# Performance work log

Hardware: AMD Instinct MI355X
Metric: run time of the kernel (lower is better)

The kernel has to match this reference:

```python
import jax, jax.numpy as jnp
from jax import lax
import numpy as np

D_MODEL = 1024
BATCH = 8
SEQ = 2048
DEPTH = 4

GRID_W = 64
CTX_LEN = 256
HEAD_DIM = 64
ROPE_THETA = 10000.0
EPS = 1e-6
Q_BLOCK = 128

GLA_HEADS = D_MODEL // 128
GLA_DK = 32
GLA_DV = 64
GLA_RANK = 16
GLA_TAU = 16.0
GLA_CHUNK = 64
GLA_QK_W = GLA_HEADS * GLA_DK
GLA_V_W = GLA_HEADS * GLA_DV
B_HEADS = D_MODEL // 128
B_KV_HEADS = 2
C_HEADS = D_MODEL // HEAD_DIM
C_KV_HEADS = 2
WINDOW = 128
FFN_HIDDEN = -(-8 * D_MODEL // (3 * 256)) * 256

EVEN_WIDTHS = (GLA_QK_W, GLA_QK_W, GLA_V_W, GLA_V_W, GLA_RANK, GLA_RANK,
               B_HEADS * HEAD_DIM, B_KV_HEADS * HEAD_DIM, B_KV_HEADS * HEAD_DIM)
EVEN_IN = sum(EVEN_WIDTHS)
EVEN_MIX = GLA_V_W + B_HEADS * HEAD_DIM
ODD_WIDTHS = (C_HEADS * HEAD_DIM, C_KV_HEADS * HEAD_DIM, C_KV_HEADS * HEAD_DIM)
ODD_IN = sum(ODD_WIDTHS)
ODD_MIX = C_HEADS * HEAD_DIM
N_EVEN = (DEPTH + 1) // 2
N_ODD = DEPTH // 2


def rms_norm(x, g):
    xf = x.astype(jnp.float32)
    y = xf * lax.rsqrt(jnp.mean(xf * xf, axis=-1, keepdims=True) + EPS)
    return y.astype(x.dtype) * g


def modulate(h, shift, scale):
    return h * (1 + scale) + shift


def split_cols(t, widths):
    idx = np.cumsum(np.array(widths))[:-1].tolist()
    return jnp.split(t, idx, axis=-1)


def heads(t, n_heads):
    return t.reshape(t.shape[0], t.shape[1], n_heads, -1)


def rope_tables(n_tokens, dtype):
    rows = n_tokens // GRID_W
    r, cidx = jnp.meshgrid(jnp.arange(rows), jnp.arange(GRID_W), indexing="ij")
    row = r.reshape(-1).astype(jnp.float32)
    col = cidx.reshape(-1).astype(jnp.float32)
    half = HEAD_DIM // 2
    inv = ROPE_THETA ** (-jnp.arange(0, half, 2, dtype=jnp.float32) / half)
    ang_r = row[:, None] * inv[None]
    ang_c = col[:, None] * inv[None]
    ang = jnp.concatenate([ang_r, ang_r, ang_c, ang_c], axis=-1)
    return jnp.cos(ang)[:, None, :].astype(dtype), jnp.sin(ang)[:, None, :].astype(dtype)


def apply_rope(x, cos, sin):
    q = HEAD_DIM // 4
    x0, x1, x2, x3 = x[..., :q], x[..., q:2 * q], x[..., 2 * q:3 * q], x[..., 3 * q:]
    rot = jnp.concatenate([-x1, x0, -x3, x2], axis=-1)
    return x * cos + rot * sin


def gla_chunk_scan(q, k, v, gk, s0):
    bn, L, H, _ = q.shape
    dv = v.shape[-1]
    nc = L // GLA_CHUNK

    def to_chunks(t):
        return t.astype(jnp.float32).reshape(bn, nc, GLA_CHUNK, H, t.shape[-1]).transpose(1, 0, 3, 2, 4)

    lower = jnp.tril(jnp.ones((GLA_CHUNK, GLA_CHUNK), dtype=bool))

    def step(S, inp):
        qc, kc, vc, gc = inp
        b = jnp.cumsum(gc, axis=2)
        o_inter = jnp.einsum("bhik,bhkv->bhiv", qc * jnp.exp(b), S)
        diff = jnp.where(lower[:, :, None], b[:, :, :, None, :] - b[:, :, None, :, :], -jnp.inf)
        A = jnp.einsum("bhik,bhjk,bhijk->bhij", qc, kc, jnp.exp(diff))
        o_intra = jnp.einsum("bhij,bhjv->bhiv", A, vc)
        b_last = b[:, :, -1]
        S = S * jnp.exp(b_last)[..., None] + jnp.einsum(
            "bhjk,bhjv->bhkv", kc * jnp.exp(b_last[:, :, None] - b), vc)
        return S, o_intra + o_inter

    S, o = lax.scan(step, s0, (to_chunks(q), to_chunks(k), to_chunks(v), to_chunks(gk)))
    o = o.transpose(1, 0, 3, 2, 4).reshape(bn, L, H, dv)
    return o, S


def dense_block_attention(q, k, v):
    bn, L, H, D = q.shape
    hkv = k.shape[2]
    nb = L // Q_BLOCK
    qb = q.reshape(bn, nb, Q_BLOCK, hkv, H // hkv, D).transpose(1, 0, 2, 3, 4, 5)
    scale = D ** -0.5

    def one(qblk):
        s = jnp.einsum("bqhgd,bkhd->bhgqk", qblk, k).astype(jnp.float32) * scale
        p = jax.nn.softmax(s, axis=-1).astype(v.dtype)
        return jnp.einsum("bhgqk,bkhd->bqhgd", p, v)

    o = lax.map(one, qb)
    return o.transpose(1, 0, 2, 3, 4, 5).reshape(bn, L, H * D)


def window_sink_attention(q, k, v, kc, vc, sink):
    bn, L, H, D = q.shape
    hkv = k.shape[2]
    g = H // hkv
    nb = L // Q_BLOCK
    band = Q_BLOCK + 2 * WINDOW
    pad = ((0, 0), (WINDOW, WINDOW), (0, 0), (0, 0))
    kp, vp = jnp.pad(k, pad), jnp.pad(v, pad)
    qb = q.reshape(bn, nb, Q_BLOCK, hkv, g, D).transpose(1, 0, 2, 3, 4, 5)
    sink_l = sink.reshape(hkv, g).astype(jnp.float32)
    scale = D ** -0.5
    s_ctx_len = kc.shape[1]

    def one(args):
        n, qblk = args
        start = n * Q_BLOCK
        kb = lax.dynamic_slice_in_dim(kp, start, band, axis=1)
        vb = lax.dynamic_slice_in_dim(vp, start, band, axis=1)
        qpos = start + jnp.arange(Q_BLOCK)
        kpos = start - WINDOW + jnp.arange(band)
        valid = (jnp.abs(qpos[:, None] - kpos[None, :]) <= WINDOW) & (kpos >= 0)[None] & (kpos < L)[None]
        s_loc = jnp.einsum("bqhgd,bkhd->bhgqk", qblk, kb).astype(jnp.float32) * scale
        s_loc = jnp.where(valid, s_loc, -jnp.inf)
        s_ctx = jnp.einsum("bqhgd,bkhd->bhgqk", qblk, kc).astype(jnp.float32) * scale
        s_sink = jnp.broadcast_to(sink_l[None, :, :, None, None], s_loc.shape[:-1] + (1,))
        p = jax.nn.softmax(jnp.concatenate([s_loc, s_ctx, s_sink], axis=-1), axis=-1).astype(v.dtype)
        return (jnp.einsum("bhgqk,bkhd->bqhgd", p[..., :band], vb)
                + jnp.einsum("bhgqk,bkhd->bqhgd", p[..., band:band + s_ctx_len], vc))

    o = lax.map(one, (jnp.arange(nb), qb))
    return o.transpose(1, 0, 2, 3, 4, 5).reshape(bn, L, H * D)


def ctx_sink_attention(q, k, v, sink):
    bn, Lc, H, D = q.shape
    hkv = k.shape[2]
    g = H // hkv
    qg = q.reshape(bn, Lc, hkv, g, D)
    s = jnp.einsum("bqhgd,bkhd->bhgqk", qg, k).astype(jnp.float32) * D ** -0.5
    s_sink = jnp.broadcast_to(sink.reshape(hkv, g).astype(jnp.float32)[None, :, :, None, None], s.shape[:-1] + (1,))
    p = jax.nn.softmax(jnp.concatenate([s, s_sink], axis=-1), axis=-1)[..., :Lc].astype(v.dtype)
    return jnp.einsum("bhgqk,bkhd->bqhgd", p, v).reshape(bn, Lc, H * D)


def even_mixer(hx, hc, w_in, w_out, gk_w, gk_b, gla_g, qn_g, kn_g, cos, sin, with_ctx):
    def project(h):
        gq, gkk, gv, gg, lr_f, lr_b, bq, bk, bv = split_cols(h @ w_in, EVEN_WIDTHS)
        dec_f = jax.nn.log_sigmoid((lr_f @ gk_w[0] + gk_b[0]).astype(jnp.float32)) / GLA_TAU
        dec_b = jax.nn.log_sigmoid((lr_b @ gk_w[1] + gk_b[1]).astype(jnp.float32)) / GLA_TAU
        gla = (heads(gq, GLA_HEADS) * GLA_DK ** -0.5, heads(gkk, GLA_HEADS), heads(gv, GLA_HEADS),
               gg, heads(dec_f, GLA_HEADS), heads(dec_b, GLA_HEADS))
        att = (rms_norm(heads(bq, B_HEADS), qn_g), rms_norm(heads(bk, B_KV_HEADS), kn_g), heads(bv, B_KV_HEADS))
        return gla, att

    (qx, kx, vx, gx, dfx, dbx), (aqx, akx, avx) = project(hx)
    (qc, kc, vc, gc, dfc, dbc), (aqc, akc, avc) = project(hc)

    def flip(t):
        return t[:, ::-1]

    s0 = jnp.zeros((hc.shape[0], GLA_HEADS, GLA_DK, GLA_DV), jnp.float32)
    ocf, s_f = gla_chunk_scan(qc, kc, vc, dfc, s0)
    ocb, s_b = gla_chunk_scan(flip(qc), flip(kc), flip(vc), flip(dbc), s0)
    oxf, _ = gla_chunk_scan(qx, kx, vx, dfx, s_f)
    oxb, _ = gla_chunk_scan(flip(qx), flip(kx), flip(vx), flip(dbx), s_b)

    def gla_out(o, gate):
        o = rms_norm(o.astype(gate.dtype), gla_g) * jax.nn.silu(heads(gate, GLA_HEADS))
        return o.reshape(o.shape[0], o.shape[1], GLA_V_W)

    aqx, akx = apply_rope(aqx, cos, sin), apply_rope(akx, cos, sin)
    k_all = jnp.concatenate([akx, akc], axis=1)
    v_all = jnp.concatenate([avx, avc], axis=1)
    ax = dense_block_attention(aqx, k_all, v_all)
    ox = jnp.concatenate([gla_out(oxf + flip(oxb), gx), ax], axis=-1) @ w_out
    if not with_ctx:
        return ox, None
    ac = dense_block_attention(aqc, akc, avc)
    oc = jnp.concatenate([gla_out(ocf + flip(ocb), gc), ac], axis=-1) @ w_out
    return ox, oc


def odd_mixer(hx, hc, w_in, w_out, sink, cos, sin, with_ctx):
    qx, kx, vx = split_cols(hx @ w_in, ODD_WIDTHS)
    qc, kc, vc = split_cols(hc @ w_in, ODD_WIDTHS)
    qx = apply_rope(heads(qx, C_HEADS), cos, sin)
    kx = apply_rope(heads(kx, C_KV_HEADS), cos, sin)
    vx = heads(vx, C_KV_HEADS)
    qc, kc, vc = heads(qc, C_HEADS), heads(kc, C_KV_HEADS), heads(vc, C_KV_HEADS)
    ox = window_sink_attention(qx, kx, vx, kc, vc, sink) @ w_out
    if not with_ctx:
        return ox, None
    oc = ctx_sink_attention(qc, kc, vc, sink) @ w_out
    return ox, oc


def swiglu(h, w1, w3, w2):
    return (jax.nn.silu(h @ w1) * (h @ w3)) @ w2


def setup_inputs(seed: int = 0) -> dict:
    key = jax.random.key(seed)
    ks = jax.random.split(key, 24)

    def nrm(k, shape, scale):
        return jax.random.normal(k, shape, jnp.float32) * scale

    def gain(k, shape):
        return 1.0 + nrm(k, shape, 0.02)

    D = D_MODEL
    return {
        "x": nrm(ks[0], (BATCH, SEQ, D), 1.0),
        "c": nrm(ks[1], (BATCH, D), 1.0),
        "ctx": nrm(ks[2], (BATCH, CTX_LEN, D), 1.0),
        "c_ctx": nrm(ks[3], (D,), 1.0),
        "ada_w": nrm(ks[4], (DEPTH, D, 6 * D), D ** -0.5),
        "ada_b": nrm(ks[5], (DEPTH, 6 * D), 0.02),
        "norm1_g": gain(ks[6], (DEPTH, D)),
        "norm2_g": gain(ks[7], (DEPTH, D)),
        "ffn_w1": nrm(ks[8], (DEPTH, D, FFN_HIDDEN), D ** -0.5),
        "ffn_w3": nrm(ks[9], (DEPTH, D, FFN_HIDDEN), D ** -0.5),
        "ffn_w2": nrm(ks[10], (DEPTH, FFN_HIDDEN, D), FFN_HIDDEN ** -0.5),
        "mixab_w_in": nrm(ks[11], (N_EVEN, D, EVEN_IN), D ** -0.5),
        "mixab_w_out": nrm(ks[12], (N_EVEN, EVEN_MIX, D), EVEN_MIX ** -0.5),
        "gla_gk_w": nrm(ks[13], (N_EVEN, 2, GLA_RANK, GLA_QK_W), GLA_RANK ** -0.5),
        "gla_gk_b": nrm(ks[14], (N_EVEN, 2, GLA_QK_W), 0.02),
        "gla_norm_g": gain(ks[15], (N_EVEN, GLA_DV)),
        "attn_qnorm_g": gain(ks[16], (N_EVEN, HEAD_DIM)),
        "attn_knorm_g": gain(ks[17], (N_EVEN, HEAD_DIM)),
        "win_w_in": nrm(ks[18], (N_ODD, D, ODD_IN), D ** -0.5),
        "win_w_out": nrm(ks[19], (N_ODD, ODD_MIX, D), ODD_MIX ** -0.5),
        "win_sink": nrm(ks[20], (N_ODD, C_HEADS), 0.5),
        "final_g": gain(ks[21], (D,)),
    }


def reference(x, c, ctx, c_ctx, ada_w, ada_b, norm1_g, norm2_g, ffn_w1, ffn_w3, ffn_w2,
              mixab_w_in, mixab_w_out, gla_gk_w, gla_gk_b, gla_norm_g, attn_qnorm_g, attn_knorm_g,
              win_w_in, win_w_out, win_sink, final_g):
    n_tokens = x.shape[1]
    cos, sin = rope_tables(n_tokens, x.dtype)
    sc = jax.nn.silu(c)
    scc = jax.nn.silu(c_ctx)[None]
    xc = ctx
# ... rest of the reference not shown
```

## Files before the change

### kernel.hip

```cpp
#define GLAC_GATE_EARLY 1
#define RESID_VIA_LDS 1
#define MK_PER_PHASE 0
#define KSPLIT_DOWN 4
#include <hip/hip_runtime.h>
#include <hip/hip_bf16.h>
#include <cstdio>
#include <cstdint>
#include <cmath>
namespace cfg {
constexpr int D = 1024, NB = 8, SEQ = 2048, CTX = 256, RB = SEQ + CTX  , M = NB * RB  , FFH = 2816;
constexpr int LDE = 2560  , LDO = 1280, DEPTH = 4;
constexpr float EPS = 1e-6f, LOG2E = 1.4426950408889634f, C2 = 0.125f * 1.4426950408889634f;
constexpr int E_GQ = 0, E_GK = 256, E_GV = 512, E_GG = 1024, E_BQ = 1536, E_BK = 2048, E_BV = 2176, E_LR = 2304;
constexpr int O_Q = 0, O_K = 1024, O_V = 1152;
}
__device__ __forceinline__ int olane() { int l; asm volatile("v_mbcnt_lo_u32_b32 %0, -1, 0\n\tv_mbcnt_hi_u32_b32 %0, -1, %0" : "=v"(l)); return l; }
__device__ __forceinline__ int obid() { int b = blockIdx.x; asm volatile("" : "+s"(b)); return b; }
__device__ __forceinline__ int ogrid() { int g = gridDim.x; asm volatile("" : "+s"(g)); return g; }
namespace xl {
template <int CTRL> __device__ __forceinline__ float dpp_mov(float v) { return __builtin_bit_cast(float, __builtin_amdgcn_update_dpp(0, __builtin_bit_cast(int, v), CTRL, 0xf, 0xf, false)); }
__device__ __forceinline__ float xor1(float v) { return dpp_mov<0xB1>(v); }
__device__ __forceinline__ float xor2(float v) { return dpp_mov<0x4E>(v); }
__device__ __forceinline__ float xor16(float v) { return __builtin_bit_cast(float, __builtin_amdgcn_ds_swizzle(__builtin_bit_cast(int, v), 0x401F)); }
__device__ __forceinline__ float add_xor32(float v) { const unsigned u = __builtin_bit_cast(unsigned, v); auto r = __builtin_amdgcn_permlane32_swap(u, u, false, false); return __builtin_bit_cast(float, (unsigned)r[0]) + __builtin_bit_cast(float, (unsigned)r[1]); }
__device__ __forceinline__ float sum8(float v) { v += xor1(v); v += xor2(v); v += dpp_mov<0x141>(v); return v; }
__device__ __forceinline__ float sum16(float v) { v = sum8(v); v += dpp_mov<0x140>(v); return v; }
__device__ __forceinline__ float sum64(float v) { v = sum16(v);
    const int i = __builtin_bit_cast(int, v);
    return (__builtin_bit_cast(float, __builtin_amdgcn_readlane(i, 0)) + __builtin_bit_cast(float, __builtin_amdgcn_readlane(i, 16))) + (__builtin_bit_cast(float, __builtin_amdgcn_readlane(i, 32)) + __builtin_bit_cast(float, __builtin_amdgcn_readlane(i, 48))); }
}
namespace fwpost { struct Ctx; __device__ __forceinline__ void run(const Ctx& c, int pm, int pn, int tid); }
namespace pg8 {
#define PG8_LAS __attribute__((address_space(3)))
typedef unsigned short bf16_t;
typedef short bf16x8 __attribute__((ext_vector_type(8)));
typedef float f32x4 __attribute__((ext_vector_type(4)));
typedef unsigned u32x4 __attribute__((ext_vector_type(4)));
constexpr int BM = 256, BK = 64, HALF = 128, HTB = HALF * BK * 2  , STAGE_BYTES = 8 * HTB, NXCD = 8, WGM = 8;

__host__ __device__ __forceinline__ int lds_byte(int r, int c) { const int st = (r >> 4) * 2 + (c >> 5), rr = r & 15, cc = c & 31, ob = rr * 64 + cc * 2; return st * 1024 + (ob ^ (((ob >> 9) & 1) << 5)); }
__host__ __device__ __forceinline__ void stage_rc(int b, int& R, int& C) { const int st = b / 1024, sb = b % 1024, swz = sb ^ (((sb >> 9) & 1) << 5); R = (st >> 1) * 16 + swz / 64; C = (st & 1) * 32 + (swz % 64) / 2; }
__host__ __device__ __forceinline__ int perm32(int rho) { const int n = rho >> 4, i = rho & 15; return 8 * (i >> 2) + 4 * n + (i & 3); }

struct Unit { int pm, pn; int kt0, nkt, sp, sl, ul, ord; int rl; };
struct Gemm { const bf16_t* A; const bf16_t* Bt; int M, N, K; float* slab; unsigned* cnt; };

struct StaticOrder {
    int nM, nN, nwg, G, c;
    __host__ __device__ void init(int M, int N, int G_, int c_) { nM = M / BM; nN = N / BM; nwg = nM * nN; G = G_; c = c_; }
    __host__ __device__ bool next(int i, Unit& u) const { return at((long)i * G + c, u); }
    __host__ __device__ bool at(const long L, Unit& u) const {
        if (L >= nwg) return false;
        int wgid = (int)L; { const int q = nwg / NXCD, r = nwg % NXCD, xcd = wgid % NXCD, off = wgid / NXCD; wgid = (xcd < r ? xcd * (q + 1) : r * (q + 1) + (xcd - r) * q) + off; }
// ... 90 lines not shown
        const u32x2 w = *(const u32x2*)(xin_b + m * 1024 + col);
        const f32x4 xn = up4(w[0], w[1]) + *(const f32x4*)(gate_base + 6144 * bk + col) * v;
        *(u32x2*)(xout_b + m * 1024 + col) = (u32x2){cvt_pk_bf16(xn[0], xn[1]), cvt_pk_bf16(xn[2], xn[3])};
        if (emit) {
            const f32x4 gv = *(const f32x4*)(ngain + col) * (*(const f32x4*)(nscale_base + 6144 * bk + col) + 1.f), xg = xn * gv;
            *(u32x2*)(XG + m * 1024 + col) = (u32x2){cvt_pk_bf16(xg[0], xg[1]), cvt_pk_bf16(xg[2], xg[3])};
            float ss = (xn[0] * xn[0] + xn[1] * xn[1]) + (xn[2] * xn[2] + xn[3] * xn[3]);
            ss = xl::sum64(ss);
            if (c < 16) SQ[m * 16 + u.pn * 4 + (c >> 2)] = (c == 0) ? ss : 0.f;
        }
    }
    __device__ __forceinline__ void operator()(const f32x4 (&acc)[2][2][4][2], const Unit& u, int wr, int wc, int fr_in, int fq_in) const {
        int fr = fr_in, fq = fq_in; asm volatile("" : "+v"(fr), "+v"(fq));
        const int bk = batch_kind(u.pm);
        const int col0 = u.pn * BM + wc * 32 + 8 * fq;
        const bf16_t* xib = xin_b + (size_t)u.pm * BM * 1024 + col0; bf16_t* xob = xout_b + (size_t)u.pm * BM * 1024 + col0;
        const float* gate = gate_base + 6144 * bk + col0;
        f32x4 gv[2][2], nv[2][2];
#pragma unroll
        for (int bj = 0; bj < 2; ++bj)
#pragma unroll
            for (int n = 0; n < 2; ++n) { gv[bj][n] = *(const f32x4*)(gate + bj * HALF + n * 4);
                if (emit) nv[bj][n] = *(const f32x4*)(ngain + col0 + bj * HALF + n * 4) * (*(const f32x4*)(nscale_base + 6144 * bk + col0 + bj * HALF + n * 4) + 1.f); }
        bf16_t* xg = XG + (size_t)u.pm * BM * 1024 + col0; float* sq = SQ + (size_t)u.pm * BM * 16 + u.pn * 4 + wc;
        u32x4 x7[2]; x7[0] = (u32x4){0u, 0u, 0u, 0u}; x7[1] = x7[0];
        if (RESID_LDS && u.rl) {
#pragma unroll
            for (int bj = 0; bj < 2; ++bj) x7[bj] = *(const u32x4*)(xib + (size_t)(HALF + wr * 64 + 48 + fr) * 1024 + bj * HALF); }
#pragma unroll
        for (int q0 = 0; q0 < 8; q0 += RESID_GRP) {
            u32x4 xv[RESID_GRP][2];
#pragma unroll
            for (int q = 0; q < RESID_GRP; ++q) { const int ai = (q0 + q) >> 2, m = (q0 + q) & 3; const size_t ro = (size_t)(ai * HALF + wr * 64 + m * 16 + fr) * 1024;
                if (RESID_LDS && u.rl) {
#pragma unroll
                    for (int bj = 0; bj < 2; ++bj) xv[q][bj] = q0 + q < 7 ? *(const PG8_LAS u32x4*)(ring + rbuf(q0 + q < 7 ? q0 + q : 0) + (wr * 16 + fr) * 512 + (((wc * 4 + fq + bj * 16) ^ fr) * 16)) : x7[bj];
                } else {
#pragma unroll
                    for (int bj = 0; bj < 2; ++bj) xv[q][bj] = *(const u32x4*)(xib + ro + bj * HALF); } }
#pragma unroll
            for (int q = 0; q < RESID_GRP; ++q) { const int ai = (q0 + q) >> 2, m = (q0 + q) & 3; const int rt = ai * HALF + wr * 64 + m * 16 + fr; const size_t ro = (size_t)rt * 1024; float ss = 0.f;
#pragma unroll
                for (int bj = 0; bj < 2; ++bj) { const f32x4 x0 = up4(xv[q][bj][0], xv[q][bj][1]) + gv[bj][0] * acc[ai][bj][m][0], x1 = up4(xv[q][bj][2], xv[q][bj][3]) + gv[bj][1] * acc[ai][bj][m][1];
                    *(u32x4*)(xob + ro + bj * HALF) = (u32x4){cvt_pk_bf16(x0[0], x0[1]), cvt_pk_bf16(x0[2], x0[3]), cvt_pk_bf16(x1[0], x1[1]), cvt_pk_bf16(x1[2], x1[3])};
                    if (emit) { const f32x4 y0 = x0 * nv[bj][0], y1 = x1 * nv[bj][1];
                        *(u32x4*)(xg + ro + bj * HALF) = (u32x4){cvt_pk_bf16(y0[0], y0[1]), cvt_pk_bf16(y0[2], y0[3]), cvt_pk_bf16(y1[0], y1[1]), cvt_pk_bf16(y1[2], y1[3])};
                        ss += ((x0[0] * x0[0] + x0[1] * x0[1]) + (x0[2] * x0[2] + x0[3] * x0[3])) + ((x1[0] * x1[0] + x1[1] * x1[1]) + (x1[2] * x1[2] + x1[3] * x1[3])); } }
                if (emit) { ss += xl::xor16(ss); ss = xl::add_xor32(ss); if (fq == 0) sq[(size_t)rt * 16] = ss; } }
            asm volatile("" ::: "memory");
        }
    }
};
struct RowSched {
    StaticOrder so; int mode; int G, c, R, rem, sp, npairs, skew, lead, a;
    __device__ void init(int mode_, int N, int G_, int c_, int K, int max_sp = 1, int skew_ = 0) {
        mode = mode_; so.init((mode_ == 0 ? 72 : (mode_ == 1 ? 64 : 8)) * BM, N, G_, c_); G = G_; c = c_; npairs = K / (2 * BK); skew = skew_;
        R = (so.nwg + G - 1) / G; rem = so.nwg - (R - 1) * G; sp = rem < G ? G / rem : 1; if (sp > max_sp) sp = max_sp; if (sp > npairs) sp = npairs; if (sp < 2) sp = 1;
        a = R; lead = 0; if (skew > 0) { const int left = so.nwg - a * (G - skew); lead = left > 0 ? (left + skew - 1) / skew : 0; sp = 1; }
#ifdef NO_KSPLIT
        sp = 1;
#endif
    }
    __device__ __forceinline__ bool next(int i, Unit& u) const {
        u.kt0 = 0; u.nkt = 2 * npairs; u.sp = 1; u.sl = 0; u.ul = 0; u.ord = i; u.rl = 0;
        if (skew > 0) {
            long L;
            if (c >= skew) { if (i >= a) return false; L = (long)i * (G - skew) + (c - skew); if (L >= (long)a * (G - skew)) return false; }
            else { if (i >= lead) return false; L = (long)a * (G - skew) + (long)c * lead + i; }
            if (!so.at(L, u)) return false;
        } else if (i < R - 1 || sp == 1) { if (!so.next(i, u)) return false; }
        else { if (i > R - 1 || c >= rem * sp) return false;
            const int sl = c / rem, ul = c - sl * rem; if (!so.at((long)(R - 1) * G + ul, u)) return false;
            const int base = npairs / sp, extra = npairs - base * sp;
            u.sp = sp; u.sl = sl; u.ul = ul; u.kt0 = 2 * (sl * base + (sl < extra ? sl : extra)); u.nkt = 2 * (base + (sl < extra ? 1 : 0)); }
        if (mode == 1) u.pm += u.pm >> 3; else if (mode == 2) u.pm = 9 * u.pm + 8;
        return true; }
    __device__ __forceinline__ void a_ready(const Unit&) const {}
    __device__ __forceinline__ void done(const Unit&) const {}
};
__device__ __forceinline__ void st_sc1(float* p, const f32x4 v) { asm volatile("global_store_dwordx4 %0, %1, off sc1\n\ts_nop 1" :: "v"(p), "v"(v) : "memory"); }
template <class Epi, int SP> __device__ __forceinline__ void split_reduce(const Unit& u, const Epi& E, const float* s0, int tid) {
    const int r0 = (256 * u.sl) / SP, r1 = (256 * (u.sl + 1)) / SP; constexpr int CW = Epi::SLAB_W / 4;
    for (int idx = tid; idx < (r1 - r0) * CW; idx += 512) {
        const int row = r0 + idx / CW, c = (idx % CW) * 4; const float* p = s0 + (size_t)row * 256 + c;
        f32x4 a = (f32x4){0.f, 0.f, 0.f, 0.f}, b = (f32x4){0.f, 0.f, 0.f, 0.f};
#pragma unroll
        for (int s = 0; s < SP; ++s) { a += *(const f32x4*)(p + (size_t)s * 65536); if (Epi::PAIR) b += *(const f32x4*)(p + (size_t)s * 65536 + 128); }
        E.slab(u, row, c, a, b);
    }
}
template <class Epi> __device__ __forceinline__ void split_epilogue(const f32x4 (&acc)[2][2][4][2], const Unit& u, const Epi& E, const Gemm& g, int tid, int wr, int wc, int fr, int fq) {
    float* s0 = g.slab + (size_t)u.ul * u.sp * 65536; float* my = s0 + (size_t)u.sl * 65536;
#pragma unroll
    for (int ai = 0; ai < 2; ++ai)
#pragma unroll
        for (int m = 0; m < 4; ++m) { float* rp = my + (size_t)(ai * HALF + wr * 64 + m * 16 + fr) * 256 + wc * 32;
#pragma unroll
            for (int bj = 0; bj < 2; ++bj)
#pragma unroll
                for (int n = 0; n < 2; ++n) st_sc1(rp + bj * HALF + (Epi::PERM ? 8 * fq + 4 * n : 16 * n + 4 * fq), acc[ai][bj][m][n]); }
    asm volatile("s_waitcnt vmcnt(0)" ::: "memory");
    __syncthreads();
    if (tid == 0) {
        unsigned* cw = g.cnt + 16 * u.ul;
        __hip_atomic_fetch_add(cw, 1u, __ATOMIC_RELAXED, __HIP_MEMORY_SCOPE_AGENT);
        unsigned spin = 0;
        while (__hip_atomic_load(cw, __ATOMIC_RELAXED, __HIP_MEMORY_SCOPE_AGENT) < (unsigned)u.sp) { __builtin_amdgcn_s_sleep(2); if (++spin > (1u << 22)) break; }
        __builtin_amdgcn_fence(__ATOMIC_ACQUIRE, "agent");
        asm volatile("s_waitcnt vmcnt(0)" ::: "memory");
    }
    __syncthreads();
    switch (u.sp) {
        case 2: split_reduce<Epi, 2>(u, E, s0, tid); break; case 3: split_reduce<Epi, 3>(u, E, s0, tid); break; case 4: split_reduce<Epi, 4>(u, E, s0, tid); break; case 5: split_reduce<Epi, 5>(u, E, s0, tid); break;
        case 6: split_reduce<Epi, 6>(u, E, s0, tid); break; case 7: split_reduce<Epi, 7>(u, E, s0, tid); break; default: split_reduce<Epi, 8>(u, E, s0, tid); break; }
}
template <class Epi, class Sched, bool ALIGN_EPI = false, bool SP2 = false>
// ... 516 lines not shown
    }
    if (PF) load_g(gnp, gn);
    GLA_LDSWAIT();
    const bf16* sp = X.SB + ((size_t)(X.bh * 2 + DIR) * 36 + c) * 2048;
    bf16x8 sf[2][2];
#pragma unroll
    for (int s = 0; s < 2; ++s) { sf[s][0] = *(const bf16x8*)(sp + (r32) * 32 + 16 * s + 8 * hi); sf[s][1] = *(const bf16x8*)(sp + (r32 + 32) * 32 + 16 * s + 8 * hi); }
    const GLAS char* vb = vt + ((lane >> 4) & 1) * 32 + (lane & 3) * 8 + (4 * hi + ((lane & 15) >> 2)) * 64;
#pragma unroll
    for (int qh = 0; qh < 2; ++qh) {
        constexpr bool dummy = false; (void)dummy;
        const bool use0 = !(DIR == 1 && qh == 1), use1 = !(DIR == 0 && qh == 0);
        f32x16 p0 = f32x16{}, p1 = f32x16{};
        bf16x8 bq[2];
#pragma unroll
        for (int s = 0; s < 2; ++s) {
            bq[s] = *(const GLAS bf16x8*)(qt + (32 * qh + r32) * KT_STRIDE + (16 * s + 8 * hi) * 2);
            if (use0) { const bf16x8 a0 = *(const GLAS bf16x8*)(kt + r32 * KT_STRIDE + (16 * s + 8 * hi) * 2); p0 = GLA_MFMA(a0, bq[s], p0); }
            if (use1) { const bf16x8 a1 = *(const GLAS bf16x8*)(kt + (32 + r32) * KT_STRIDE + (16 * s + 8 * hi) * 2); p1 = GLA_MFMA(a1, bq[s], p1); }
        }
        const int iq = 32 * qh + r32;
#pragma unroll
        for (int r = 0; r < 16; ++r) { const int j0 = crow(r, hi), j1 = 32 + j0;
            if (DIR == 0) { if (use0 && j0 > iq) p0[r] = 0.f; if (use1 && j1 > iq) p1[r] = 0.f; } else { if (use0 && j0 < iq) p0[r] = 0.f; if (use1 && j1 < iq) p1[r] = 0.f; } }
#pragma unroll
        for (int ks = 0; ks < 4; ++ks) {
            if ((ks < 2) ? !use0 : !use1) continue;
            const f32x16& p = (ks < 2) ? p0 : p1; const int r0 = (ks & 1) * 8;
            const u32x4 pw = (u32x4){pk2(p[r0], p[r0 + 1]), pk2(p[r0 + 2], p[r0 + 3]), pk2(p[r0 + 4], p[r0 + 5]), pk2(p[r0 + 6], p[r0 + 7])};
            const bf16x8 pa = __builtin_bit_cast(bf16x8, pw);
            const s16x4 l0 = vtr(vb + ks * 1024), h0 = vtr(vb + ks * 1024 + 512), l1 = vtr(vb + 4096 + ks * 1024), h1 = vtr(vb + 4096 + ks * 1024 + 512);
            o[qh][0] = GLA_MFMA(pa, ((bf16x8){l0[0], l0[1], l0[2], l0[3], h0[0], h0[1], h0[2], h0[3]}), o[qh][0]);
            o[qh][1] = GLA_MFMA(pa, ((bf16x8){l1[0], l1[1], l1[2], l1[3], h1[0], h1[1], h1[2], h1[3]}), o[qh][1]);
        }
#pragma unroll
        for (int s = 0; s < 2; ++s) { o[qh][0] = GLA_MFMA(bq[s], sf[s][0], o[qh][0]); o[qh][1] = GLA_MFMA(bq[s], sf[s][1], o[qh][1]); }
    }
    GLA_LDSWAIT();
}
__device__ __forceinline__ void stage_c(const Ctx& X, int c, GLAS char* wl, int lane_in) {
    int lane = lane_in; asm volatile("" : "+v"(lane));
    f32x16 o[2][2]; o[0][0] = f32x16{}; o[0][1] = f32x16{}; o[1][0] = f32x16{}; o[1][1] = f32x16{};
    float g0[32], g1[32]; u32x4 kraw[4], qraw[4];
    { const size_t row = X.mbase + 64 * c + lane; const bf16* pr = X.P + (size_t)(64 * c + lane) * LD + X.h * 32;
      load_g(X.DEC + ((size_t)0 * M + row) * 256 + X.h * 32, g0);
#pragma unroll
      for (int j = 0; j < 4; ++j) { kraw[j] = *(const u32x4*)(pr + cfg::E_GK + 8 * j); qraw[j] = *(const u32x4*)(pr + cfg::E_GQ + 8 * j); } }
    load_vtile(X.P + (size_t)(64 * c) * LD + cfg::E_GV + X.h * 64, wl + C_VT, lane);
    stage_c_dir<0, true>(X, c, wl, lane, o, g0, kraw, qraw, X.DEC + ((size_t)1 * M + X.mbase + 64 * c + lane) * 256 + X.h * 32, g1);
    stage_c_dir<1, false>(X, c, wl, lane, o, g1, kraw, qraw, nullptr, g0);
    asm volatile("" : "+v"(lane));
    const int r32 = lane & 31, hi = lane >> 5;
    const float gn0 = X.gg[r32], gn1 = X.gg[r32 + 32];
#ifdef GLAC_GATE_EARLY
    const bf16* gp = X.P + (size_t)(64 * c + lane) * LD + cfg::E_GG + X.h * 64;
    u32x4 gv[8];
#pragma unroll
    for (int j = 0; j < 8; ++j) gv[j] = *(const u32x4*)(gp + 8 * j);
#endif
    GLAS char* stg = wl;
#pragma unroll
    for (int qh = 0; qh < 2; ++qh)
#pragma unroll
        for (int r = 0; r < 16; ++r) {
            const float ss = sum32(o[qh][0][r] * o[qh][0][r] + o[qh][1][r] * o[qh][1][r]);
            const float rs = __builtin_amdgcn_rsqf(ss * (1.f / 64.f) + cfg::EPS);
            GLAS char* rp = stg + (32 * qh + crow(r, hi)) * KH_STRIDE + r32 * 2;
            *(GLAS unsigned short*)rp = f2bf(o[qh][0][r] * rs * gn0); *(GLAS unsigned short*)(rp + 64) = f2bf(o[qh][1][r] * rs * gn1);
        }
    GLA_LDSWAIT();
    bf16* mp = X.MIX + (X.mbase + 64 * c + lane) * 1024 + X.h * 64;
#ifndef GLAC_GATE_EARLY
    const bf16* gp = X.P + (size_t)(64 * c + lane) * LD + cfg::E_GG + X.h * 64;
    u32x4 gv[8];
#pragma unroll
    for (int j = 0; j < 8; ++j) gv[j] = *(const u32x4*)(gp + 8 * j);
#endif
#pragma unroll
    for (int j = 0; j < 8; ++j) {
        const u32x4 ov = *(const GLAS u32x4*)(stg + lane * KH_STRIDE + 16 * j); u32x4 res;
#pragma unroll
        for (int q = 0; q < 4; ++q) {
            const float a0 = __builtin_bit_cast(float, gv[j][q] << 16), a1 = __builtin_bit_cast(float, gv[j][q] & 0xffff0000u);
            const float v0 = __builtin_bit_cast(float, ov[q] << 16), v1 = __builtin_bit_cast(float, ov[q] & 0xffff0000u);
            res[q] = pk2(v0 * (a0 * __builtin_amdgcn_rcpf(1.f + ex(-a0))), v1 * (a1 * __builtin_amdgcn_rcpf(1.f + ex(-a1))));
        }
        *(u32x4*)(mp + 8 * j) = res;
    }
    GLA_LDSWAIT();
}
__device__ __forceinline__ Ctx ctx_of(const Ctx& B0, int bh) { Ctx X = B0; const int b = bh >> 3; X.h = bh & 7; X.bh = bh; X.mbase = (size_t)b * cfg::RB; X.P = B0.P + (size_t)b * cfg::RB * LD; return X; }
__device__ __forceinline__ int gla_task(int i, int total, int gw, int NGW, int wid) {
    const int full = total / NGW, left = total - full * NGW, G = NGW >> 3;
    if (i < full) return i * NGW + gw;
    if (i == full) { const int e = wid * G + (gw >> 3); return e < left ? full * NGW + e : -1; }
    return -1;
}
__device__ __forceinline__ void phase_a(const Ctx& B0, GLAS char* lds, int gw, int NGW, int wid, int lane) {
    GLAS char* wl = lds + wid * WAVE_LDS;
    for (int i = 0;; ++i) { const int t = gla_task(i, 64 * 72, gw, NGW, wid); if (t < 0) break; const int bh = t / 72, r = t - bh * 72; const Ctx X = ctx_of(B0, bh); if (r & 1) stage_a<1>(X, r >> 1, wl, lane); else stage_a<0>(X, r >> 1, wl, lane); }
}
__device__ __forceinline__ void phase_c(const Ctx& B0, GLAS char* lds, int gw, int NGW, int wid, int lane) {
    GLAS char* wl = lds + wid * WAVE_LDS;
    for (int i = 0;; ++i) { const int t = gla_task(i, 64 * 36, gw, NGW, wid); if (t < 0) break; const int bh = t / 36, c = t - bh * 36; const Ctx X = ctx_of(B0, bh); stage_c(X, c, wl, lane); }
}
#ifndef UB_BATCH
#define UB_BATCH 18
#endif
__device__ __forceinline__ void unit_b(const Ctx& X, GLAS char* lds, const int tid) {
    const int dir = tid >> 8, dv = (tid >> 2) & 63, k8 = (tid & 3) * 8;
    float S[8];
#pragma unroll
    for (int i = 0; i < 8; ++i) S[i] = 0.f;
    const size_t base = (size_t)(X.bh * 2 + dir) * 36;
    const bf16* __restrict__ USp = X.US + base * 2048 + dv * 32 + k8; bf16* __restrict__ SBp = X.SB + base * 2048 + dv * 32 + k8;
    GLAS float* dl = (GLAS float*)lds;
    { const float* __restrict__ src = X.DD + (size_t)X.bh * 2 * 36 * 32;
      const f32x4 a = *(const f32x4*)(src + 4 * tid); f32x4 b = (f32x4){0.f, 0.f, 0.f, 0.f}; if (tid < 64) b = *(const f32x4*)(src + 2048 + 4 * tid);
      *(GLAS f32x4*)(dl + 4 * tid) = a; if (tid < 64) *(GLAS f32x4*)(dl + 2048 + 4 * tid) = b; }
    const GLAS float* dk = dl + dir * 36 * 32 + k8;
#pragma unroll
    for (int s0 = 0; s0 < 36; s0 += UB_BATCH) {
        u32x4 uw[UB_BATCH];
#pragma unroll
        for (int j = 0; j < UB_BATCH; ++j) { const int s = s0 + j, cc = dir == 0 ? (s < 4 ? 32 + s : s - 4) : 35 - s; uw[j] = *(const u32x4*)(USp + (size_t)cc * 2048); }
        if (s0 == 0) { GLA_LDSWAIT(); __syncthreads(); }
#pragma unroll
        for (int j = 0; j < UB_BATCH; ++j) {
            const int s = s0 + j, cc = dir == 0 ? (s < 4 ? 32 + s : s - 4) : 35 - s;
            *(u32x4*)(SBp + (size_t)cc * 2048) = (u32x4){pk2(S[0], S[1]), pk2(S[2], S[3]), pk2(S[4], S[5]), pk2(S[6], S[7])};
// ... 241 lines not shown
        for (int j = 0; j < 4; ++j) { const f32x4 sc = *(const f32x4*)(mp + 256 * j); const f32x4 y = v[j] * gv[j] * (sc + 1.f);
            o8[64 * j] = (unsigned long long)pk2(y.x, y.y) | ((unsigned long long)pk2(y.z, y.w) << 32);
            x8[64 * j] = (unsigned long long)pk2(v[j].x, v[j].y) | ((unsigned long long)pk2(v[j].z, v[j].w) << 32); }
    }
}
__device__ __forceinline__ void cb_layer(ArgP A, int l, LAS unsigned char* lds, int wslot, int nslots, int tid, int lane) {
    LAS float* sh = (LAS float*)lds;
    const float* mod = (const float*)(A->ws + WS_MOD) + (size_t)l * 9 * 6144;
    for (int e = tid; e < 2 * 9 * 1024; e += 512) { const int w2 = e / 9216, r = e - w2 * 9216, j = r >> 10, k = r & 1023; sh[e] = mod[(size_t)j * 6144 + (w2 ? 3 * D : 0) + k]; }
    __syncthreads();
    if (wslot >= 0) {
        const int odd = l & 1, nin = odd ? LDO : LDE, total = nin + 2 * FFH;
        const bf16* wl = (const bf16*)(A->ws + WS_W + w_layer_off(l)); const bf16* w13 = (const bf16*)((const unsigned char*)wl + (odd ? W_IN_O : W_IN_E) + W_OUT);
        float* cb = (float*)(A->ws + WS_CB);
        for (int n = wslot; n < total; n += nslots) {
            const bool up = n >= nin; const bf16* wr = up ? w13 + (size_t)(n - nin) * D : wl + (size_t)n * D;
            const v4u w0 = *(const v4u*)(wr + lane * 16), w1 = *(const v4u*)(wr + lane * 16 + 8);
            float wv[16];
#pragma unroll
            for (int q = 0; q < 4; ++q) { wv[2 * q] = __builtin_bit_cast(float, w0[q] << 16); wv[2 * q + 1] = __builtin_bit_cast(float, w0[q] & 0xffff0000u); wv[8 + 2 * q] = __builtin_bit_cast(float, w1[q] << 16); wv[8 + 2 * q + 1] = __builtin_bit_cast(float, w1[q] & 0xffff0000u); }
            const LAS float* sp = sh + (up ? 9216 : 0) + lane * 16;
            float acc[9];
#pragma unroll
            for (int j = 0; j < 9; ++j) { float a = 0.f;
#pragma unroll
                for (int q = 0; q < 4; ++q) { const f32x4 s4 = *(const LAS f32x4*)(sp + j * 1024 + 4 * q); a += (wv[4 * q] * s4[0] + wv[4 * q + 1] * s4[1]) + (wv[4 * q + 2] * s4[2] + wv[4 * q + 3] * s4[3]); }
                acc[j] = wave_sum(a); }
            if (lane < 9) { float v = acc[0];
#pragma unroll
                for (int j = 1; j < 9; ++j) v = lane == j ? acc[j] : v;
                cb[up ? (size_t)9 * LDE + (size_t)lane * 2 * FFH + (n - nin) : (size_t)lane * LDE + n] = v; }
        }
    }
    __syncthreads();
}
template <class Sched> __device__ __forceinline__ void rtab_build(const Sched& S, const float* SQ, LAS float* rtab, int tid) {
    f32x4 v[4][4]; bool ok[4];
#pragma unroll
    for (int it = 0; it < 4; ++it) { const int e = tid + 512 * it; pg8::Unit u; ok[it] = (e < 7 * 256) && S.next(e >> 8, u);
        const f32x4* p = (const f32x4*)(SQ + ((size_t)(ok[it] ? u.pm : 0) * 256 + (e & 255)) * 16);
#pragma unroll
        for (int q = 0; q < 4; ++q) v[it][q] = p[q]; }
#pragma unroll
    for (int it = 0; it < 4; ++it) { const f32x4 a = v[it][0], b = v[it][1], c = v[it][2], d = v[it][3];
        const float s = ((a[0] + a[1]) + (a[2] + a[3])) + ((b[0] + b[1]) + (b[2] + b[3])) + ((c[0] + c[1]) + (c[2] + c[3])) + ((d[0] + d[1]) + (d[2] + d[3]));
        if (ok[it]) rtab[tid + 512 * it] = __builtin_amdgcn_rsqf(s * (1.f / D) + EPS); }
    __syncthreads();
}
__device__ __forceinline__ void final_phase(ArgP A, int gw, int NGW, int lane) {
    const bf16* X = (const bf16*)(A->ws + WS_HN);
    f32x4 gv[4];
#pragma unroll
    for (int j = 0; j < 4; ++j) gv[j] = *(const f32x4*)(A->in[I_FG] + lane * 4 + 256 * j);
    constexpr int FIN_U = 4;
    for (int r0 = gw; r0 < NB * SEQ; r0 += NGW * FIN_U) {
        unsigned long long w[FIN_U][4];
#pragma unroll
        for (int q = 0; q < FIN_U; ++q) { const int r = r0 + q * NGW; const int rc = r < NB * SEQ ? r : gw; const int b = rc >> 11, t = rc & 2047;
            const unsigned long long* xr = (const unsigned long long*)(X + ((size_t)b * RB + t) * D) + lane;
#pragma unroll
            for (int j = 0; j < 4; ++j) w[q][j] = xr[64 * j]; }
#pragma unroll
        for (int q = 0; q < FIN_U; ++q) { const int r = r0 + q * NGW; if (r >= NB * SEQ) break;
            f32x4 v[4]; float s = 0.f;
#pragma unroll
            for (int j = 0; j < 4; ++j) { const unsigned lo = (unsigned)w[q][j], hi = (unsigned)(w[q][j] >> 32);
                v[j] = (f32x4){__builtin_bit_cast(float, lo << 16), __builtin_bit_cast(float, lo & 0xffff0000u), __builtin_bit_cast(float, hi << 16), __builtin_bit_cast(float, hi & 0xffff0000u)};
                s += (v[j].x * v[j].x + v[j].y * v[j].y) + (v[j].z * v[j].z + v[j].w * v[j].w); }
            const float rr = __builtin_amdgcn_rsqf(wave_sum(s) * (1.f / D) + EPS);
            float* orow = A->out + (size_t)r * D + lane * 4;
#pragma unroll
            for (int j = 0; j < 4; ++j) *(f32x4*)(orow + 256 * j) = v[j] * rr * gv[j]; }
    }
}
typedef unsigned u32x4v __attribute__((ext_vector_type(4)));
__device__ __forceinline__ float xor_sum8(float v) { return xl::sum8(v); }
__device__ __forceinline__ void head8(float (&x)[8], int lane, bool norm, const float (&gain)[8], bool latent, const float2* tab, int t, float outscale) {
    if (norm) { float ss = 0.f;
#pragma unroll
        for (int j = 0; j < 8; ++j) ss += x[j] * x[j];
        const float rs = __builtin_amdgcn_rsqf(xor_sum8(ss) * (1.f / 64.f) + EPS);
#pragma unroll
        for (int j = 0; j < 8; ++j) x[j] *= rs * gain[j]; }
    if (latent) {
        const int pos = (lane & 4) ? (t & 63) : (t >> 6); const f32x4* tp = (const f32x4*)(tab + pos * 16 + 8 * (lane & 1));
        const bool second = lane & 2;
#pragma unroll
        for (int j4 = 0; j4 < 4; ++j4) { const f32x4 cs = tp[j4];
            const float p0 = xl::xor2(x[2 * j4]), p1 = xl::xor2(x[2 * j4 + 1]);
            x[2 * j4] = x[2 * j4] * cs[0] + (second ? p0 : -p0) * cs[1]; x[2 * j4 + 1] = x[2 * j4 + 1] * cs[2] + (second ? p1 : -p1) * cs[3]; }
    }
#pragma unroll
    for (int j = 0; j < 8; ++j) x[j] *= outscale;
}
__device__ __forceinline__ void unpack8(const u32x4v w, float (&x)[8]) {
#pragma unroll
    for (int j = 0; j < 4; ++j) { x[2 * j] = __builtin_bit_cast(float, w[j] << 16); x[2 * j + 1] = __builtin_bit_cast(float, w[j] & 0xffff0000u); } }
__device__ __forceinline__ u32x4v pack8(const float (&x)[8]) { u32x4v w; w[0] = pk2(x[0], x[1]); w[1] = pk2(x[2], x[3]); w[2] = pk2(x[4], x[5]); w[3] = pk2(x[6], x[7]); return w; }
}
namespace fwpost {
struct Ctx { unsigned short* P; int ld; int even; const float* qn; const float* kn; const float2* tab; const float* LR; float* DEC; const float* gkw; const float* gkb; };
__device__ __forceinline__ void run(const Ctx& c, int pm, int pn, int tid_in) {
    using namespace fw;
    int tid = tid_in; asm volatile("" : "+v"(tid));
    const int lane = tid & 63, wave = __builtin_amdgcn_readfirstlane(tid >> 6); const int b = pm / 9, j = pm - 9 * b; const bool latent = j < 8; const int t0 = 256 * j;
    const size_t m0 = (size_t)pm * 256;
    const bool ktile = c.even ? pn == 8 : pn == 4;
    float gain[8];
#pragma unroll
    for (int q = 0; q < 8; ++q) gain[q] = c.even ? (ktile ? c.kn : c.qn)[8 * (lane & 7) + q] : 1.f;
    if (!ktile) return;
    if (c.even || latent) {
        unsigned short* p0 = c.P + (m0 + wave * 32 + (lane >> 4)) * c.ld + pn * 256 + 8 * (lane & 15);
#pragma nounroll
        for (int h4 = 0; h4 < 2; ++h4) {
            u32x4v raw[4];
#pragma unroll
            for (int s = 0; s < 4; ++s) raw[s] = *(const u32x4v*)(p0 + (size_t)(16 * h4 + 4 * s) * c.ld);
#pragma unroll
            for (int s = 0; s < 4; ++s) { float x[8]; unpack8(raw[s], x); head8(x, lane, c.even, gain, latent, c.tab, t0 + wave * 32 + 16 * h4 + 4 * s + (lane >> 4), 1.f); raw[s] = pack8(x); }
#pragma unroll
            for (int s = 0; s < 4; ++s) *(u32x4v*)(p0 + (size_t)(16 * h4 + 4 * s) * c.ld) = raw[s];
        }
    }
}
// ... 79 lines not shown
    __syncthreads();
    const int wave_s = __builtin_amdgcn_readfirstlane(threadIdx.x >> 6);
    const int ph_lo = A_.ph_lo, ph_hi = A_.ph_hi;
    gu32* ctl = (gu32*)(A_.ws + WS_CTL);
    XcdBarrier bar; bar.bar = (unsigned*)(ctl + CW_BAR); bar.x = 0; bar.st = nullptr;
    const bool multi = (ph_hi - ph_lo) > 1;
    if (multi) bar = xcd_barrier_post((unsigned*)(ctl + CW_BAR), MISC + 8);
    int rep_ = 0;
#pragma nounroll
    for (int ph = ph_lo; ph < ph_hi; ++ph) {
        if (!phase_active(ph)) continue;
        ArgP A = (ArgP)__builtin_amdgcn_kernarg_segment_ptr(); asm volatile("" : "+s"(A));
        const int lane = olane(), wave = wave_s, tid = wave * 64 + lane;
        const int G = ogrid(), bx = obid(), vcu = (G % 8 == 0) ? (bx % 8) * (G / 8) + bx / 8 : bx;
        const int gw = vcu * NWAVES + wave, NGW = G * NWAVES;
        if (ph == 0) {
#ifndef NO_P0M
            p0_mods(A, ldsl, 0, 1, vcu, G, tid, lane, wave);
#endif
            __syncthreads();
#ifndef NO_P0W
            conv_layer(A, 0, ldsl, gw, NGW, lane, wave);
#endif
#ifndef NO_P0T
            if (vcu == G - 1) p0_tab(A, tid);
#endif
        } else if (ph == N_PHASES - 1) {
            final_phase(A, gw, NGW, lane);
        } else {
            const int l = (ph - 1) / PH_PER_LAYER, s = (ph - 1) - l * PH_PER_LAYER, i = l >> 1; const bool odd = l & 1, with_ctx = l < DEPTH - 1;
            unsigned char* wl = A->ws + WS_W + w_layer_off(l); const size_t w_in_b = odd ? W_IN_O : W_IN_E;
            const float* mod = (const float*)(A->ws + WS_MOD) + (size_t)l * 9 * 6144;
            if (s == S_NORM1) { cb_layer(A, 0, ldsl, gw, NGW, tid, lane); xg_phase(A, gw, NGW, lane); }
            else if (s == S_G1) {
                pg8::Gemm g{(const pg8::bf16_t*)(A->ws + WS_HN), (const pg8::bf16_t*)wl, M, odd ? LDO : LDE, D, (float*)(A->ws + WS_SLAB), (unsigned*)(A->ws + WS_CTL) + CW_SPLIT + (4 * l + 0) * 2048};
                pg8::RowSched S; S.init(0, odd ? LDO : LDE, G, bx, D);
                rtab_build(S, (const float*)(A->ws + WS_SQ), (LAS float*)(ldsl + RTAB_OFF), tid);
                const fwpost::Ctx pc{(unsigned short*)(A->ws + WS_PROJ), odd ? LDO : LDE, odd ? 0 : 1, A->in[I_QNG] + i * 64, A->in[I_KNG] + i * 64, (const float2*)(A->ws + WS_TAB), (const float*)(A->ws + WS_LR),
                                     (float*)(A->ws + WS_DEC), A->in[I_GKW] + (size_t)i * 2 * 16 * 256, A->in[I_GKB] + (size_t)i * 512};
                pg8::EpiProj E{(pg8::bf16_t*)(A->ws + WS_PROJ), odd ? LDO : LDE, (float*)(A->ws + WS_LR), odd ? -1 : 9, (const LAS float*)(ldsl + RTAB_OFF), (const float*)(A->ws + WS_CB), LDE, &pc, odd ? 4 : 8, odd ? 4 : 8};
#ifndef NO_G1
                pg8::gemm_phase<pg8::EpiProj, pg8::RowSched, true, true>(ldsl, g, S, E, tid);
#endif
            }
            else if (s == S_GLAA) { gla::phase_a(gla_base(A, i), (__attribute__((address_space(3))) char*)ldsl, gw, NGW, wave, lane); }
            else if (s == S_GLAC) { gla::phase_c(gla_base(A, i), (__attribute__((address_space(3))) char*)ldsl, gw, NGW, wave, lane); }
            else if (s == S_MIX) { if (odd) mixer_odd(A, l, with_ctx, (char*)lds, MISC, tid, rep_, vcu, G); else mixer_even(A, l, ldsl, (char*)lds, MISC, tid, rep_); }
            else {
                const bool do_resid = s == S_G2 || s == S_G4 || (s == S_G3 && with_ctx && rep_ == 0), do_up = s == S_G3 || s == S_G3B;
                {
                    const bool down = s == S_G4; const int rows = s == S_G2 ? 1 : (s == S_G3 ? 2 : (with_ctx ? 0 : 1));
                    int t_ = tid; asm volatile("" : "+v"(t_));
                    if (do_resid) {
                        pg8::Gemm g{(const pg8::bf16_t*)(A->ws + (down ? WS_H : WS_MIX)), (const pg8::bf16_t*)(wl + w_in_b + (down ? W_OUT + W_13 : 0)), M, D, down ? FFH : D, (float*)(A->ws + WS_SLAB), (unsigned*)(A->ws + WS_CTL) + CW_SPLIT + (4 * l + (down ? 3 : 1)) * 2048};
                        pg8::RowSched S; S.init(rows, D, G, bx, down ? FFH : D, down ? KSPLIT_DOWN : 1);
#ifdef REPEAT_MASK
                        const bool dry_ = ((REPEAT_MASK >> s) & 1) && rep_ < REPEAT_N && REPEAT_OK(ph) && s != S_G3;
#endif
                        const bool emit = !(down && l + 1 == DEPTH); const int nl = down ? l + 1 : l;
                        const bool last = down && l + 1 == DEPTH;
                        pg8::bf16_t* XB = (pg8::bf16_t*)A->out; pg8::bf16_t* XM = (pg8::bf16_t*)(A->ws + WS_XMID);
                        pg8::bf16_t* xo = last ? (pg8::bf16_t*)(A->ws + WS_HN) : (down ? XB : XM);
#ifdef REPEAT_MASK
                        if (dry_) xo = (pg8::bf16_t*)(A->ws + WS_SLAB);
#endif
                        pg8::EpiResid E{down ? XM : XB, xo, mod + (down ? 5 : 2) * D,
                                        emit, (pg8::bf16_t*)(A->ws + WS_HN), (float*)(A->ws + WS_SQ), (down ? A->in[I_N1G] : A->in[I_N2G]) + (size_t)(emit ? nl : 0) * D,
                                        (const float*)(A->ws + WS_MOD) + (size_t)(emit ? nl : 0) * 9 * 6144 + (down ? 1 : 4) * D, ldsl};
#ifndef NO_G2
                        pg8::gemm_phase<pg8::EpiResid, pg8::RowSched, true, true>(ldsl, g, S, E, t_);
#endif
                        if (down && l + 1 < DEPTH && rep_ == 0) {
                            const int busy = S.sp > 1 ? S.rem * S.sp : (S.rem < G ? S.rem : 0);
                            const bool all = busy >= G || busy == 0, mine = all || bx >= busy;
                            const int ln2 = olane();
                            cb_layer(A, l + 1, ldsl, mine ? (all ? gw : (bx - busy) * NWAVES + wave) : -1, all ? NGW : (G - busy) * NWAVES, wave * 64 + ln2, ln2);
                        }
                    }
                }
                {
                    const int rows = s == S_G3 ? 1 : 2, skew = (s == S_G3 && with_ctx) ? 32 : 0;
                    int t_ = tid; asm volatile("" : "+v"(t_));
                    if (do_up) {
                        pg8::Gemm g{(const pg8::bf16_t*)(A->ws + WS_HN), (const pg8::bf16_t*)(wl + w_in_b + W_OUT), M, 2 * FFH, D, (float*)(A->ws + WS_SLAB), (unsigned*)(A->ws + WS_CTL) + CW_SPLIT + (4 * l + 2) * 2048};
                        pg8::RowSched S; S.init(rows, 2 * FFH, G, bx, D, 1, skew);
                        rtab_build(S, (const float*)(A->ws + WS_SQ), (LAS float*)(ldsl + RTAB_OFF), t_);
                        pg8::EpiSwiglu E{(pg8::bf16_t*)(A->ws + WS_H), FFH, (const LAS float*)(ldsl + RTAB_OFF), (const float*)(A->ws + WS_CB) + (size_t)9 * LDE, 2 * FFH};
#ifndef NO_G3
                        pg8::gemm_phase<pg8::EpiSwiglu, pg8::RowSched, true, true>(ldsl, g, S, E, t_);
#endif
                        if (s == S_G3 && skew > 0 && l + 1 < DEPTH && rep_ == 0 && bx < skew) { const int ln2 = olane(); p0_mods(A, ldsl, l + 1, 1, bx, skew, wave * 64 + ln2, ln2, wave); }
                        if (s == S_G3B && rep_ == 0) {
                            const int busy = S.so.nwg < G ? S.so.nwg : G;
                            const int ln2 = olane();
                            if (busy >= G) conv_layer(A, l + 1, ldsl, gw, NGW, ln2, wave); else if (bx >= busy) conv_layer(A, l + 1, ldsl, (bx - busy) * NWAVES + wave, (G - busy) * NWAVES, ln2, wave);
                        }
                    }
                }
            }
        }
#ifdef REPEAT_BAR
        if (ph + 1 < ph_hi) xcd_barrier(bar, tid == 0);
#endif
#ifdef REPEAT_MASK
        { const int s_ = (ph == 0) ? 12 : (ph == N_PHASES - 1 ? 13 : ((ph - 1) % PH_PER_LAYER)); if (((REPEAT_MASK >> s_) & 1) && rep_ < REPEAT_N && REPEAT_OK(ph)) { ++rep_; --ph; xcd_barrier(bar, tid == 0); continue; } rep_ = 0; }
#endif
        if (ph + 1 < ph_hi) xcd_barrier(bar, tid == 0);
    }
}

inline int grid_size() {
    static int grid = 0;
    if (grid == 0) {
        int dev = 0, cus = 0, per_cu = 0;
        if (hipGetDevice(&dev) != hipSuccess || hipDeviceGetAttribute(&cus, hipDeviceAttributeMultiprocessorCount, dev) != hipSuccess) { grid = -1; return grid; }
        if (hipFuncSetAttribute((const void*)fwd, hipFuncAttributeMaxDynamicSharedMemorySize, LDS_BYTES) != hipSuccess) { grid = -1; return grid; }
        if (hipOccupancyMaxActiveBlocksPerMultiprocessor(&per_cu, (const void*)fwd, NWAVES * 64, LDS_BYTES) != hipSuccess || per_cu < 1) per_cu = 1;
        (void)hipGetLastError();
        grid = cus;
    }
    return grid;
}
inline void launch_phases(hipStream_t st, const Args& a0, int lo, int hi) { Args a = a0; a.ph_lo = lo; a.ph_hi = hi; hipLaunchKernelGGL(fwd, dim3(grid_size()), dim3(NWAVES * 64), LDS_BYTES, st, a); }
inline Args make_args(void* const* d_in, void* d_out, void* d_ws) { Args a{}; for (int i = 0; i < 22; ++i) a.in[i] = (const float*)d_in[i]; a.out = (float*)d_out; a.ws = (unsigned char*)d_ws; return a; }
}
#ifndef MK_PER_PHASE
// ... 13 lines not shown
```

Baseline: 2.487 ms.

## Split down-projection GEMM into full-tile and k-split tail passes

Adds a DOWN_TWO_PASS mode where the residual/down GEMM phase runs in two passes: the full rounds first, then the final k-split tail round via RowSched index bounds. The aim is to isolate the split-K tail so that it can be scheduled separately from the regular tiles. The change also removes the early gate loads in the GLA stage (GLAC_GATE_EARLY disabled) and drops the 4-way unrolled loads in the final RMSNorm loop. Together these trade memory-level parallelism for lower register pressure and add an extra gemm_phase invocation with its own setup cost.

```diff
diff --git a/kernel.hip b/kernel.hip
--- a/kernel.hip
+++ b/kernel.hip
@@ -1,4 +1,4 @@
-#define GLAC_GATE_EARLY 1
+#define DOWN_TWO_PASS 1
 #define RESID_VIA_LDS 1
 #define MK_PER_PHASE 0
 #define KSPLIT_DOWN 4
@@ -195,7 +195,7 @@
     }
 };
 struct RowSched {
-    StaticOrder so; int mode; int G, c, R, rem, sp, npairs, skew, lead, a;
+    StaticOrder so; int mode; int G, c, R, rem, sp, npairs, skew, lead, a; int i_lo = 0, i_hi = 0x7fffffff;
     __device__ void init(int mode_, int N, int G_, int c_, int K, int max_sp = 1, int skew_ = 0) {
         mode = mode_; so.init((mode_ == 0 ? 72 : (mode_ == 1 ? 64 : 8)) * BM, N, G_, c_); G = G_; c = c_; npairs = K / (2 * BK); skew = skew_;
         R = (so.nwg + G - 1) / G; rem = so.nwg - (R - 1) * G; sp = rem < G ? G / rem : 1; if (sp > max_sp) sp = max_sp; if (sp > npairs) sp = npairs; if (sp < 2) sp = 1;
@@ -204,7 +204,8 @@
         sp = 1;
 #endif
     }
-    __device__ __forceinline__ bool next(int i, Unit& u) const {
+    __device__ __forceinline__ bool next(int i_, Unit& u) const {
+        const int i = i_ + i_lo; if (i >= i_hi) return false;
         u.kt0 = 0; u.nkt = 2 * npairs; u.sp = 1; u.sl = 0; u.ul = 0; u.ord = i; u.rl = 0;
         if (skew > 0) {
             long L;
@@ -827,12 +828,6 @@
     asm volatile("" : "+v"(lane));
     const int r32 = lane & 31, hi = lane >> 5;
     const float gn0 = X.gg[r32], gn1 = X.gg[r32 + 32];
-#ifdef GLAC_GATE_EARLY
-    const bf16* gp = X.P + (size_t)(64 * c + lane) * LD + cfg::E_GG + X.h * 64;
-    u32x4 gv[8];
-#pragma unroll
-    for (int j = 0; j < 8; ++j) gv[j] = *(const u32x4*)(gp + 8 * j);
-#endif
     GLAS char* stg = wl;
 #pragma unroll
     for (int qh = 0; qh < 2; ++qh)
@@ -844,13 +839,10 @@
             *(GLAS unsigned short*)rp = f2bf(o[qh][0][r] * rs * gn0); *(GLAS unsigned short*)(rp + 64) = f2bf(o[qh][1][r] * rs * gn1);
         }
     GLA_LDSWAIT();
-    bf16* mp = X.MIX + (X.mbase + 64 * c + lane) * 1024 + X.h * 64;
-#ifndef GLAC_GATE_EARLY
-    const bf16* gp = X.P + (size_t)(64 * c + lane) * LD + cfg::E_GG + X.h * 64;
+    const bf16* gp = X.P + (size_t)(64 * c + lane) * LD + cfg::E_GG + X.h * 64; bf16* mp = X.MIX + (X.mbase + 64 * c + lane) * 1024 + X.h * 64;
     u32x4 gv[8];
 #pragma unroll
     for (int j = 0; j < 8; ++j) gv[j] = *(const u32x4*)(gp + 8 * j);
-#endif
 #pragma unroll
     for (int j = 0; j < 8; ++j) {
         const u32x4 ov = *(const GLAS u32x4*)(stg + lane * KH_STRIDE + 16 * j); u32x4 res;
@@ -1198,25 +1190,17 @@
     f32x4 gv[4];
 #pragma unroll
     for (int j = 0; j < 4; ++j) gv[j] = *(const f32x4*)(A->in[I_FG] + lane * 4 + 256 * j);
-    constexpr int FIN_U = 4;
-    for (int r0 = gw; r0 < NB * SEQ; r0 += NGW * FIN_U) {
-        unsigned long long w[FIN_U][4];
-#pragma unroll
-        for (int q = 0; q < FIN_U; ++q) { const int r = r0 + q * NGW; const int rc = r < NB * SEQ ? r : gw; const int b = rc >> 11, t = rc & 2047;
-            const unsigned long long* xr = (const unsigned long long*)(X + ((size_t)b * RB + t) * D) + lane;
-#pragma unroll
-            for (int j = 0; j < 4; ++j) w[q][j] = xr[64 * j]; }
-#pragma unroll
-        for (int q = 0; q < FIN_U; ++q) { const int r = r0 + q * NGW; if (r >= NB * SEQ) break;
-            f32x4 v[4]; float s = 0.f;
-#pragma unroll
-            for (int j = 0; j < 4; ++j) { const unsigned lo = (unsigned)w[q][j], hi = (unsigned)(w[q][j] >> 32);
-                v[j] = (f32x4){__builtin_bit_cast(float, lo << 16), __builtin_bit_cast(float, lo & 0xffff0000u), __builtin_bit_cast(float, hi << 16), __builtin_bit_cast(float, hi & 0xffff0000u)};
-                s += (v[j].x * v[j].x + v[j].y * v[j].y) + (v[j].z * v[j].z + v[j].w * v[j].w); }
-            const float rr = __builtin_amdgcn_rsqf(wave_sum(s) * (1.f / D) + EPS);
-            float* orow = A->out + (size_t)r * D + lane * 4;
-#pragma unroll
-            for (int j = 0; j < 4; ++j) *(f32x4*)(orow + 256 * j) = v[j] * rr * gv[j]; }
+    for (int r = gw; r < NB * SEQ; r += NGW) {
+        const int b = r >> 11, t = r & 2047; const unsigned long long* xr = (const unsigned long long*)(X + ((size_t)b * RB + t) * D) + lane;
+        f32x4 v[4]; float s = 0.f;
+#pragma unroll
+        for (int j = 0; j < 4; ++j) { const unsigned long long w = xr[64 * j]; const unsigned lo = (unsigned)w, hi = (unsigned)(w >> 32);
+            v[j] = (f32x4){__builtin_bit_cast(float, lo << 16), __builtin_bit_cast(float, lo & 0xffff0000u), __builtin_bit_cast(float, hi << 16), __builtin_bit_cast(float, hi & 0xffff0000u)};
+            s += (v[j].x * v[j].x + v[j].y * v[j].y) + (v[j].z * v[j].z + v[j].w * v[j].w); }
+        const float rr = __builtin_amdgcn_rsqf(wave_sum(s) * (1.f / D) + EPS);
+        float* orow = A->out + (size_t)r * D + lane * 4;
+#pragma unroll
+        for (int j = 0; j < 4; ++j) *(f32x4*)(orow + 256 * j) = v[j] * rr * gv[j];
     }
 }
 typedef unsigned u32x4v __attribute__((ext_vector_type(4)));
@@ -1402,8 +1386,20 @@
                     const bool down = s == S_G4; const int rows = s == S_G2 ? 1 : (s == S_G3 ? 2 : (with_ctx ? 0 : 1));
                     int t_ = tid; asm volatile("" : "+v"(t_));
                     if (do_resid) {
+                        int busy_ = 0;
+#pragma nounroll
+                        for (int pass = 0; pass < 2; ++pass) {
+                        int tp_ = wave * 64 + olane(); asm volatile("" : "+v"(tp_));
                         pg8::Gemm g{(const pg8::bf16_t*)(A->ws + (down ? WS_H : WS_MIX)), (const pg8::bf16_t*)(wl + w_in_b + (down ? W_OUT + W_13 : 0)), M, D, down ? FFH : D, (float*)(A->ws + WS_SLAB), (unsigned*)(A->ws + WS_CTL) + CW_SPLIT + (4 * l + (down ? 3 : 1)) * 2048};
                         pg8::RowSched S; S.init(rows, D, G, bx, down ? FFH : D, down ? KSPLIT_DOWN : 1);
+#ifdef DOWN_TWO_PASS
+                        const bool two = S.sp > 1;
+#else
+                        const bool two = false;
+#endif
+                        if (pass == 1 && !two) break;
+                        if (two) { if (pass == 0) S.i_hi = S.R - 1; else S.i_lo = S.R - 1; }
+                        busy_ = S.sp > 1 ? S.rem * S.sp : (S.rem < G ? S.rem : 0);
 #ifdef REPEAT_MASK
                         const bool dry_ = ((REPEAT_MASK >> s) & 1) && rep_ < REPEAT_N && REPEAT_OK(ph) && s != S_G3;
 #endif
@@ -1418,10 +1414,11 @@
                                         emit, (pg8::bf16_t*)(A->ws + WS_HN), (float*)(A->ws + WS_SQ), (down ? A->in[I_N1G] : A->in[I_N2G]) + (size_t)(emit ? nl : 0) * D,
                                         (const float*)(A->ws + WS_MOD) + (size_t)(emit ? nl : 0) * 9 * 6144 + (down ? 1 : 4) * D, ldsl};
 #ifndef NO_G2
-                        pg8::gemm_phase<pg8::EpiResid, pg8::RowSched, true, true>(ldsl, g, S, E, t_);
-#endif
+                        pg8::gemm_phase<pg8::EpiResid, pg8::RowSched, true, true>(ldsl, g, S, E, tp_);
+#endif
+                        }
                         if (down && l + 1 < DEPTH && rep_ == 0) {
-                            const int busy = S.sp > 1 ? S.rem * S.sp : (S.rem < G ? S.rem : 0);
+                            const int busy = busy_;
                             const bool all = busy >= G || busy == 0, mine = all || bx >= busy;
                             const int ln2 = olane();
                             cb_layer(A, l + 1, ldsl, mine ? (all ? gw : (bx - busy) * NWAVES + wave) : -1, all ? NGW : (G - busy) * NWAVES, wave * 64 + ln2, ln2);
```

After: 2.451 ms. No clear change (-1.5%).
